# Optimization experiments

Measured on AMD Instinct MI355X. Metric: run time of the kernel, lower is better.

## Reference

```python
import math
import jax, jax.numpy as jnp
from jax import lax
import numpy as np

D_MODEL = 1024
BATCH = 8
SEQ = 2048
DEPTH = 1

PLE_DIM = 256
Q_BLOCK = 128

NSA_HEADS = 8
NSA_GROUPS = 2
NSA_HPG = NSA_HEADS // NSA_GROUPS
HEAD_DIM = 64
CMP_BLOCK = 32
CMP_STRIDE = 16
CMP_HIDDEN = 256
SEL_BLOCK = 64
SEL_TOPK = 8
WINDOW = 512
SEL_FORCE = 1.0e4

DIFF_HEADS = 4
DIFF_DH = 64
DIFF_VDIM = 2 * DIFF_DH

PEER_HEADS = 8
PEER_NKEYS = 128
PEER_NEXPERTS = PEER_NKEYS * PEER_NKEYS
PEER_DKEY = 256
PEER_TOPK = 16
PEER_CHUNK = 128

NSA_WIDTH = NSA_HEADS * HEAD_DIM
NSA_KV = NSA_GROUPS * HEAD_DIM
DIFF_QK = DIFF_HEADS * DIFF_DH
DIFF_WIDTH = DIFF_HEADS * DIFF_VDIM
IN_SPLITS = (NSA_WIDTH, 6 * NSA_KV, 3 * NSA_HEADS, 2 * DIFF_QK, 2 * DIFF_QK, DIFF_WIDTH, D_MODEL, D_MODEL)
IN_COLS = NSA_WIDTH + 6 * NSA_KV + 3 * NSA_HEADS + 4 * DIFF_QK + DIFF_WIDTH + 2 * D_MODEL

DEEPNORM_ALPHA = (2.0 * DEPTH) ** 0.25
DEEPNORM_BETA = (8.0 * DEPTH) ** -0.25
NEG = -1.0e30


def alibi_slopes(n):
    return jnp.exp2(-8.0 * jnp.arange(1, n + 1, dtype=jnp.float32) / n)


def layer_norm(x, g, b, eps=1e-5):
    xf = x.astype(jnp.float32)
    mu = jnp.mean(xf, axis=-1, keepdims=True)
    var = jnp.mean(jnp.square(xf - mu), axis=-1, keepdims=True)
    return ((xf - mu) * lax.rsqrt(var + eps) * g.astype(jnp.float32) + b.astype(jnp.float32)).astype(x.dtype)


def masked_softmax(s, mask):
    s = jnp.where(mask, s, NEG)
    m = jnp.max(s, axis=-1, keepdims=True)
    e = jnp.where(mask, jnp.exp(s - m), 0.0)
    return e / jnp.maximum(jnp.sum(e, axis=-1, keepdims=True), 1e-30)


def compress_kv(kv, pos_emb, w1, w2):
    S = kv.shape[2]
    nc = (S - CMP_BLOCK) // CMP_STRIDE + 1
    idx = jnp.arange(nc)[:, None] * CMP_STRIDE + jnp.arange(CMP_BLOCK)[None, :]
    blocks = kv[:, :, idx] + pos_emb
    flat = blocks.reshape(blocks.shape[:3] + (CMP_BLOCK * HEAD_DIM,))
    return jax.nn.gelu(flat @ w1, approximate=False) @ w2


def cmp_to_sel_weights(nc, n_sel):
    c0 = jnp.arange(nc)[:, None] * CMP_STRIDE
    s0 = jnp.arange(n_sel)[None, :] * SEL_BLOCK
    ov = jnp.minimum(c0 + CMP_BLOCK, s0 + SEL_BLOCK) - jnp.maximum(c0, s0)
    return jnp.clip(ov, 0, None).astype(jnp.float32) / CMP_BLOCK


def token_mixers(h, w_in, cmp_pos_k, cmp_pos_v, cmp_k_w1, cmp_k_w2, cmp_v_w1, cmp_v_w2,
                 lam_q1, lam_k1, lam_q2, lam_k2, diff_norm_g, w_branch_nsa, w_branch_diff, w_out, layer_idx):
    B, S, _ = h.shape
    dt = h.dtype
    f32 = jnp.float32
    nq = S // Q_BLOCK
    proj = h @ w_in
    cuts = np.cumsum(IN_SPLITS)[:-1].tolist()
    q_n, kv_n, g_n, q_d, k_d, v_d, gate_a, gate_b = jnp.split(proj, cuts, axis=-1)

    q_n = q_n.reshape(B, S, NSA_GROUPS, NSA_HPG, HEAD_DIM).transpose(0, 2, 3, 1, 4) * (HEAD_DIM ** -0.5)
    kv_n = kv_n.reshape(B, S, 6, NSA_GROUPS, HEAD_DIM).transpose(2, 0, 3, 1, 4)
    k_c, v_c, k_s, v_s, k_w, v_w = [kv_n[j] for j in range(6)]
    kc = compress_kv(k_c, cmp_pos_k, cmp_k_w1, cmp_k_w2)
    vc = compress_kv(v_c, cmp_pos_v, cmp_v_w1, cmp_v_w2)
    nc = kc.shape[2]
    c_end = jnp.arange(nc) * CMP_STRIDE + (CMP_BLOCK - 1)
    n_sel = S // SEL_BLOCK
    k_sel = min(SEL_TOPK, n_sel)
    sel_w = cmp_to_sel_weights(nc, n_sel)
    ks_blk = k_s.reshape(B, NSA_GROUPS, n_sel, SEL_BLOCK, HEAD_DIM)
    vs_blk = v_s.reshape(B, NSA_GROUPS, n_sel, SEL_BLOCK, HEAD_DIM)
    kw_pad = jnp.pad(k_w, ((0, 0), (0, 0), (WINDOW, 0), (0, 0)))
    vw_pad = jnp.pad(v_w, ((0, 0), (0, 0), (WINDOW, 0), (0, 0)))
    gates_n = jax.nn.sigmoid(g_n.reshape(B, nq, Q_BLOCK, NSA_GROUPS, NSA_HPG, 3)).transpose(1, 0, 3, 4, 2, 5)
    slopes_n = alibi_slopes(NSA_HEADS).reshape(NSA_GROUPS, NSA_HPG)[None, :, :, None, None]
    q_n_blk = jnp.moveaxis(q_n.reshape(B, NSA_GROUPS, NSA_HPG, nq, Q_BLOCK, HEAD_DIM), 3, 0)
    bi = jnp.arange(B)[:, None, None, None]
    gi = jnp.arange(NSA_GROUPS)[None, :, None, None]

    q_d = q_d.reshape(B, S, 2, DIFF_HEADS, DIFF_DH) * (DIFF_DH ** -0.5)
    k_d = k_d.reshape(B, S, 2, DIFF_HEADS, DIFF_DH)
    q1_blk = jnp.moveaxis(q_d[:, :, 0].transpose(0, 2, 1, 3).reshape(B, DIFF_HEADS, nq, Q_BLOCK, DIFF_DH), 2, 0)
    q2_blk = jnp.moveaxis(q_d[:, :, 1].transpose(0, 2, 1, 3).reshape(B, DIFF_HEADS, nq, Q_BLOCK, DIFF_DH), 2, 0)
    k1 = k_d[:, :, 0].transpose(0, 2, 1, 3)
    k2 = k_d[:, :, 1].transpose(0, 2, 1, 3)
    v_d = v_d.reshape(B, S, DIFF_HEADS, DIFF_VDIM).transpose(0, 2, 1, 3)
    lam_init = 0.8 - 0.6 * math.exp(-0.3 * layer_idx)
    lam = (jnp.exp(jnp.sum(lam_q1.astype(f32) * lam_k1.astype(f32)))
           - jnp.exp(jnp.sum(lam_q2.astype(f32) * lam_k2.astype(f32))) + lam_init)
    slopes_d = alibi_slopes(DIFF_HEADS)[None, :, None, None]
    key_pos = jnp.arange(S)
    norm_g = diff_norm_g.astype(f32)

    def block(args):
        i, qn, gn, qa, qb = args
        t = i * Q_BLOCK + jnp.arange(Q_BLOCK)
        dist_c = (t[:, None] - c_end[None, :]).astype(f32)
        s = jnp.einsum('bghqd,bgcd->bghqc', qn, kc).astype(f32) - slopes_n * dist_c
        p_cmp = masked_softmax(s, dist_c >= 0)
        o_cmp = jnp.einsum('bghqc,bgcd->bghqd', p_cmp.astype(dt), vc)
        imp = jnp.einsum('bghqc,cj->bgqj', p_cmp, sel_w)
        jb = jnp.arange(n_sel)[None, :]
        cur = (t // SEL_BLOCK)[:, None]
        allowed = jb * SEL_BLOCK <= t[:, None]
        forced = (jb == 0) | (jb == cur) | (jb == cur - 1)
        score = jnp.where(forced, SEL_FORCE, jnp.where(allowed, imp, -SEL_FORCE))
        _, sel = lax.top_k(score, k_sel)
        L = k_sel * SEL_BLOCK
        ks = ks_blk[bi, gi, sel].reshape(B, NSA_GROUPS, Q_BLOCK, L, HEAD_DIM)
        vs = vs_blk[bi, gi, sel].reshape(B, NSA_GROUPS, Q_BLOCK, L, HEAD_DIM)
        pos = (sel[..., None] * SEL_BLOCK + jnp.arange(SEL_BLOCK)).reshape(B, NSA_GROUPS, Q_BLOCK, L)
        dist_s = (t[None, None, :, None] - pos).astype(f32)[:, :, None]
        s = jnp.einsum('bghqd,bgqld->bghql', qn, ks).astype(f32) - slopes_n * dist_s
        o_slc = jnp.einsum('bghql,bgqld->bghqd', masked_softmax(s, dist_s >= 0).astype(dt), vs)
        kw = lax.dynamic_slice_in_dim(kw_pad, i * Q_BLOCK, WINDOW + Q_BLOCK, axis=2)
        vw = lax.dynamic_slice_in_dim(vw_pad, i * Q_BLOCK, WINDOW + Q_BLOCK, axis=2)
        wpos = i * Q_BLOCK - WINDOW + jnp.arange(WINDOW + Q_BLOCK)
        dist_w = t[:, None] - wpos[None, :]
        mask_w = (dist_w >= 0) & (dist_w < WINDOW) & (wpos[None, :] >= 0)
        s = jnp.einsum('bghqd,bgld->bghql', qn, kw).astype(f32) - slopes_n * dist_w.astype(f32)
        o_win = jnp.einsum('bghql,bgld->bghqd', masked_softmax(s, mask_w).astype(dt), vw)
        o_nsa = gn[..., 0:1] * o_cmp + gn[..., 1:2] * o_slc + gn[..., 2:3] * o_win
        o_nsa = o_nsa.transpose(0, 3, 1, 2, 4).reshape(B, Q_BLOCK, NSA_WIDTH)
        dist_d = (t[:, None] - key_pos[None, :]).astype(f32)
        mask_d = dist_d >= 0
        bias = -slopes_d * dist_d
        a1 = masked_softmax(jnp.einsum('bhqd,bhkd->bhqk', qa, k1).astype(f32) + bias, mask_d)
        a2 = masked_softmax(jnp.einsum('bhqd,bhkd->bhqk', qb, k2).astype(f32) + bias, mask_d)
        o = jnp.einsum('bhqk,bhkv->bhqv', (a1 - lam * a2).astype(dt), v_d).astype(f32)
        o = o * lax.rsqrt(jnp.mean(o * o, axis=-1, keepdims=True) + 1e-5) * norm_g * (1.0 - lam_init)
        o_diff = o.astype(dt).transpose(0, 2, 1, 3).reshape(B, Q_BLOCK, DIFF_WIDTH)
        return o_nsa, o_diff

    o_nsa, o_diff = lax.map(block, (jnp.arange(nq), q_n_blk, gates_n, q1_blk, q2_blk))
    o_nsa = jnp.moveaxis(o_nsa, 0, 1).reshape(B, S, NSA_WIDTH)
    o_diff = jnp.moveaxis(o_diff, 0, 1).reshape(B, S, DIFF_WIDTH)
    merged = (jax.nn.sigmoid(gate_a) * (o_nsa @ w_branch_nsa)
              + jax.nn.sigmoid(gate_b) * (o_diff @ w_branch_diff))
    return merged @ w_out


def peer_ffn(h, wq, subkeys1, subkeys2, u_tab, v_tab):
    B, S, D = h.shape
    f32 = jnp.float32
    q = (h @ wq).reshape(B, S, PEER_HEADS, 2, PEER_DKEY // 2)
    s1 = jnp.einsum('bshc,kc->bshk', q[:, :, :, 0], subkeys1).astype(f32)
    s2 = jnp.einsum('bshc,kc->bshk', q[:, :, :, 1], subkeys2).astype(f32)
    v1, i1 = lax.top_k(s1, PEER_TOPK)
    v2, i2 = lax.top_k(s2, PEER_TOPK)
    cand = (v1[..., :, None] + v2[..., None, :]).reshape(B, S, PEER_HEADS, PEER_TOPK * PEER_TOPK)
    cid = (i1[..., :, None] * PEER_NKEYS + i2[..., None, :]).reshape(B, S, PEER_HEADS, PEER_TOPK * PEER_TOPK)
    sc, pick = lax.top_k(cand, PEER_TOPK)
    eid = jnp.take_along_axis(cid, pick, axis=-1)
    g = jax.nn.softmax(sc, axis=-1).astype(h.dtype)
    n_chunk = (B * S) // PEER_CHUNK
    xs = h.reshape(n_chunk, PEER_CHUNK, D)
    es = eid.reshape(n_chunk, PEER_CHUNK, PEER_HEADS, PEER_TOPK)
    gs = g.reshape(n_chunk, PEER_CHUNK, PEER_HEADS, PEER_TOPK)

    def chunk(args):
        xc, ec, gc = args
        u = u_tab[ec]
        v = v_tab[ec]
        a = jax.nn.gelu(jnp.einsum('cd,chkd->chk', xc, u), approximate=False)
        return jnp.einsum('chk,chkd->cd', gc * a, v)

    return lax.map(chunk, (xs, es, gs)).reshape(B, S, D)


def setup_inputs(seed: int = 0) -> dict:
    key = jax.random.key(seed)
    ks = jax.random.split(key, 32)
    f32 = jnp.float32
    L = DEPTH

# ... rest of the reference not shown
```

## Files before the change

kernel.hip:

```cpp
#include <hip/hip_runtime.h>
#include <hip/hip_cooperative_groups.h>
#include <cstdio>
#include <cstring>
namespace cg = cooperative_groups;

#ifndef PHASE_MASK
#define PHASE_MASK 0x7ff
#endif
#ifndef REPEAT_MASK
#define REPEAT_MASK 0
#endif
#ifndef PROBE_SEL
#define PROBE_SEL 3
#endif
#ifndef EXTRA_SYNCS
#define EXTRA_SYNCS 0
#endif
#ifndef MULTI_LAUNCH
#define MULTI_LAUNCH 0
#endif

#define DI __device__ __forceinline__
typedef short bf16x8 __attribute__((ext_vector_type(8)));
typedef short s16x4 __attribute__((ext_vector_type(4)));
// ... 30 lines not shown

struct TJob { const float* src; bf16_t* dst; int ld, col0, ncols, npad, K, tile0; };
constexpr int MAXJOBS = 24;
struct Params {
  const float* in[28];
  float* out;
  unsigned char* ws;
  TJob jobs[MAXJOBS];
  int njobs, ntiles_t, ntiles_early, pad0, ph_lo, ph_hi;
};

DI unsigned pack2(float a, float b) { f32x2 v = {a, b}; return __builtin_bit_cast(unsigned, __builtin_convertvector(v, bf2_t)); }
DI bf16_t f2bf(float a) { return (bf16_t)(pack2(a, 0.f) & 0xffffu); }
DI float sigmoidf_(float x) { return __builtin_amdgcn_rcpf(1.f + __builtin_amdgcn_exp2f(-1.44269504f * x)); }
DI float geluf_(float x) { return 0.5f * x * (1.f + erff(x * 0.70710678118f)); }
DI float bflo(unsigned w) { return __uint_as_float(w << 16); }
DI float bfhi(unsigned w) { return __uint_as_float(w & 0xffff0000u); }
DI int crow_(int i, int h) { return (i & 3) + 8 * (i >> 2) + 4 * h; }
DI u32x4 cvt8(f32x4 a, f32x4 b) { u32x4 r; r[0] = pack2(a[0], a[1]); r[1] = pack2(a[2], a[3]); r[2] = pack2(b[0], b[1]); r[3] = pack2(b[2], b[3]); return r; }
DI f32x16 zero16() { f32x16 z; for (int i = 0; i < 16; ++i) z[i] = 0.f; return z; }

template <int TM, int TN, bool DEEP = true, class AL, class BL>
DI void gemm_kloop(f32x16 (&acc)[TM][TN], const int nk, AL aload, BL bload, unsigned char* smem) {
  constexpr int BM = 128 * TM, BN = 64 * TN;
  constexpr int STAGE = (BM + BN) * 144;
  const int tid = threadIdx.x, lane = tid & 63, w = tid >> 6, wr = w >> 1, wc = w & 1, l32 = lane & 31, h = lane >> 5;
  u32x4 ra0[2 * TM], rb0[TN], ra1[2 * TM], rb1[TN];
#define GLOAD(RA, RB, KT) { _Pragma("unroll") for (int i = 0; i < 2 * TM; ++i) { int c = tid + i * NTHR; RA[i] = aload(c >> 3, (c & 7) * 8, (KT)); } \
                            _Pragma("unroll") for (int i = 0; i < TN; ++i) { int c = tid + i * NTHR; RB[i] = bload(c >> 3, (c & 7) * 8, (KT)); } }
#define LSTORE(RA, RB, ST) { unsigned char* dA_ = smem + (ST) * STAGE; \
                            _Pragma("unroll") for (int i = 0; i < 2 * TM; ++i) { int c = tid + i * NTHR; *(u32x4*)(dA_ + (c >> 3) * 144 + (c & 7) * 16) = RA[i]; } \
                            _Pragma("unroll") for (int i = 0; i < TN; ++i) { int c = tid + i * NTHR; *(u32x4*)(dA_ + BM * 144 + (c >> 3) * 144 + (c & 7) * 16) = RB[i]; } }
#define COMPUTE(ST) { const unsigned char* sA = smem + (ST) * STAGE; const unsigned char* sB = sA + BM * 144; \
    _Pragma("unroll") for (int ks = 0; ks < 4; ++ks) { bf16x8 a[TM], b[TN]; \
      _Pragma("unroll") for (int tm = 0; tm < TM; ++tm) a[tm] = *(const bf16x8*)(sA + (wr * TM * 32 + tm * 32 + l32) * 144 + (ks * 2 + h) * 16); \
      _Pragma("unroll") for (int tn = 0; tn < TN; ++tn) b[tn] = *(const bf16x8*)(sB + (wc * TN * 32 + tn * 32 + l32) * 144 + (ks * 2 + h) * 16); \
      _Pragma("unroll") for (int tm = 0; tm < TM; ++tm) _Pragma("unroll") for (int tn = 0; tn < TN; ++tn) acc[tm][tn] = MFMA(a[tm], b[tn], acc[tm][tn]); } }
  if (!DEEP) {
    GLOAD(ra0, rb0, 0);
    __syncthreads();
    LSTORE(ra0, rb0, 0);
    __syncthreads();
    for (int kt = 0; kt < nk; ++kt) {
      const int cur = kt & 1;
      if (kt + 1 < nk) GLOAD(ra0, rb0, kt + 1);
      COMPUTE(cur);
      if (kt + 1 < nk) LSTORE(ra0, rb0, cur ^ 1);
      __syncthreads();
    }
    return;
  }
  GLOAD(ra0, rb0, 0);
  if (nk > 1) GLOAD(ra1, rb1, 1);
  __syncthreads();
  LSTORE(ra0, rb0, 0);
  __syncthreads();
  for (int kt = 0; kt < nk; kt += 2) {
    if (kt + 2 < nk) GLOAD(ra0, rb0, kt + 2);
    COMPUTE(0);
    if (kt + 1 < nk) LSTORE(ra1, rb1, 1);
    __syncthreads();
    if (kt + 1 >= nk) break;
    if (kt + 3 < nk) GLOAD(ra1, rb1, kt + 3);
    COMPUTE(1);
    if (kt + 2 < nk) LSTORE(ra0, rb0, 0);
    __syncthreads();
  }
#undef GLOAD
#undef LSTORE
#undef COMPUTE
}
template <int TM, int TN, class F>
DI void gemm_epi(f32x16 (&acc)[TM][TN], F f) {
  const int tid = threadIdx.x, lane = tid & 63, w = tid >> 6, wr = w >> 1, wc = w & 1, l32 = lane & 31, h = lane >> 5;
#pragma unroll
  for (int tm = 0; tm < TM; ++tm)
#pragma unroll
    for (int tn = 0; tn < TN; ++tn)
#pragma unroll
      for (int g = 0; g < 4; ++g)
        f(wr * TM * 32 + tm * 32 + 8 * g + 4 * h, wc * TN * 32 + tn * 32 + l32, acc[tm][tn][4 * g], acc[tm][tn][4 * g + 1], acc[tm][tn][4 * g + 2], acc[tm][tn][4 * g + 3]);
}
template <int TM, int TN, class F>
DI void gemm_epi_rows(f32x16 (&acc)[TM][TN], unsigned char* smem, F f) {
  const int tid = threadIdx.x, lane = tid & 63, w = tid >> 6, wr = w >> 1, wc = w & 1, l32 = lane & 31, h = lane >> 5;
  constexpr int RS = TN * 32 + 4;
  float* st = (float*)smem + w * (32 * RS);
#pragma unroll
  for (int tm = 0; tm < TM; ++tm) {
#pragma unroll
    for (int tn = 0; tn < TN; ++tn)
#pragma unroll
      for (int i = 0; i < 16; ++i) st[crow_(i, h) * RS + tn * 32 + l32] = acc[tm][tn][i];
    __builtin_amdgcn_s_waitcnt(0xc07f);
    constexpr int C4 = TN * 8;
#pragma unroll
    for (int i = 0; i < (32 * C4) / 64; ++i) {
      const int idx = i * 64 + lane, row = idx / C4, c4 = idx % C4;
      const f32x4 v = *(const f32x4*)(st + row * RS + c4 * 4);
      f(wr * TM * 32 + tm * 32 + row, wc * TN * 32 + c4 * 4, v);
    }
    __builtin_amdgcn_s_waitcnt(0xc07f);
  }
}
template <int TM, int TN, class F>
DI void gemm_epi_cols(f32x16 (&acc)[TM][TN], unsigned char* smem, F f) {
  const int tid = threadIdx.x, lane = tid & 63, w = tid >> 6, wr = w >> 1, wc = w & 1, l32 = lane & 31, h = lane >> 5;
  constexpr int RS = TN * 32 + 4;
  float* st = (float*)smem + w * (32 * RS);
#pragma unroll
  for (int tm = 0; tm < TM; ++tm) {
#pragma unroll
    for (int tn = 0; tn < TN; ++tn)
#pragma unroll
      for (int i = 0; i < 16; ++i) st[crow_(i, h) * RS + tn * 32 + l32] = acc[tm][tn][i];
    __builtin_amdgcn_s_waitcnt(0xc07f);
#pragma unroll
    for (int i = 0; i < TN * 2; ++i) {
      const int idx = i * 64 + lane, col = idx % (TN * 32), rg = idx / (TN * 32);
      float v[8];
#pragma unroll
      for (int r = 0; r < 8; ++r) v[r] = st[(rg * 8 + r) * RS + col];
      f(wr * TM * 32 + tm * 32 + rg * 8, wc * TN * 32 + col, v);
    }
    __builtin_amdgcn_s_waitcnt(0xc07f);
  }
}
template <int TM, int TN>
DI void zero_acc(f32x16 (&acc)[TM][TN]) {
#pragma unroll
  for (int a = 0; a < TM; ++a)
#pragma unroll
    for (int b = 0; b < TN; ++b) acc[a][b] = zero16();
}
DI u32x4 ldg16(const bf16_t* p) { return *(const u32x4*)p; }

DI void transpose_tile(const Params& P, int tile, unsigned char* smem) {
  const int tid = threadIdx.x;
  float* tl = (float*)smem;
  int j = 0;
  while (j + 1 < P.njobs && P.jobs[j + 1].tile0 <= tile) ++j;
  const float* src = P.jobs[j].src; bf16_t* dst = P.jobs[j].dst;
  const int ld = P.jobs[j].ld, col0 = P.jobs[j].col0, ncols = P.jobs[j].ncols, K = P.jobs[j].K;
  const int lt = tile - P.jobs[j].tile0, nkt = K >> 6, nt = lt / nkt, k0 = (lt - nt * nkt) << 6;
  __syncthreads();
#pragma unroll
  for (int i = 0; i < 8; ++i) {
    int idx = tid + i * NTHR, kk = idx >> 6, nn = idx & 63, n = nt * 64 + nn;
    tl[kk * 65 + nn] = (n < ncols) ? src[(size_t)(k0 + kk) * ld + col0 + n] : 0.f;
  }
  __syncthreads();
#pragma unroll
  for (int i = 0; i < 4; ++i) {
    int idx = tid + i * NTHR, nn = idx >> 5, kp = idx & 31;
    *(unsigned*)(dst + (size_t)(nt * 64 + nn) * K + k0 + kp * 2) = pack2(tl[(kp * 2) * 65 + nn], tl[(kp * 2 + 1) * 65 + nn]);
  }
}
DI void phase_prep(const Params& P, unsigned char* smem) {
  const int tid = threadIdx.x;
  for (int tile = blockIdx.x; tile < P.ntiles_early; tile += gridDim.x) transpose_tile(P, tile, smem);
  {
    const float* x = P.in[0]; bf16_t* xb = (bf16_t*)(P.ws + WS_XB);
    for (size_t i = (size_t)blockIdx.x * NTHR + tid; i < (size_t)T * DM / 8; i += (size_t)gridDim.x * NTHR) {
      f32x4 a = *(const f32x4*)(x + i * 8), b = *(const f32x4*)(x + i * 8 + 4);
      *(u32x4*)(xb + i * 8) = cvt8(a, b);
    }
    for (int i = blockIdx.x * NTHR + tid; i < 2 * 16384 / 8; i += gridDim.x * NTHR) {
      const int which = i >> 11, e = (i & 2047) * 8;
      const float* s = P.in[20 + which] + e;
      *(u32x4*)((bf16_t*)(P.ws + (which ? SM_SK2 : SM_SK1)) + e) = cvt8(*(const f32x4*)s, *(const f32x4*)(s + 4));
    }
  }
  if (blockIdx.x < 16) {
    const int which = tid >> 8, n = tid & 255, kb = blockIdx.x * 128;
    const float* pos = P.in[3 + which]; const float* w1 = P.in[which ? 7 : 5];
    float s = 0.f;
    for (int k = kb; k < kb + 128; ++k) s += pos[k] * w1[(size_t)k * 256 + n];
    ((float*)(P.ws + SM_CBIAS))[blockIdx.x * 512 + tid] = s;
  }
  if (blockIdx.x == 16 && tid == 0) {
    float a = 0.f, b = 0.f;
    for (int i = 0; i < 64; ++i) { a += P.in[9][i] * P.in[10][i]; b += P.in[11][i] * P.in[12][i]; }
    *(float*)(P.ws + SM_LAM) = expf(a) - expf(b) + 0.2f;
  }
}

DI void phase_inproj(const Params& P, unsigned char* smem) {
  const bf16_t* xb = (const bf16_t*)(P.ws + WS_XB);
  const bf16_t* wt = (const bf16_t*)(P.ws + WS_WINR);
  bf16_t* proj = (bf16_t*)(P.ws + R_PROJ);
  bf16_t* vT = (bf16_t*)(P.ws + R_VT);
  const int wc = (threadIdx.x >> 6) & 1;
  for (int tile = blockIdx.x; tile < 64 * 12; tile += gridDim.x) {
    const int mt = tile / 12, nt = tile - mt * 12;
    const int m0 = mt * 256, n0 = nt * 256;
    f32x16 acc[2][4]; zero_acc(acc);
    gemm_kloop<2, 4, false>(acc, 16,
      [&](int r, int ko, int kt) { return ldg16(xb + (size_t)(m0 + r) * DM + kt * 64 + ko); },
      [&](int r, int ko, int kt) { return ldg16(wt + (size_t)min(n0 + r, 2943) * DM + kt * 64 + ko); }, smem);
    const int seg = nt * 2 + wc;
    if (seg < 17) {
      const float sc = (seg < 4 || (seg >= 8 && seg < 12)) ? 0.125f : 1.f;
      const bool sg = (seg == 16);
      gemm_epi_rows<2, 4>(acc, smem, [&](int m, int n, f32x4 v) {
        if (sg) { v[0] = sigmoidf_(v[0]); v[1] = sigmoidf_(v[1]); v[2] = sigmoidf_(v[2]); v[3] = sigmoidf_(v[3]); }
        else v *= sc;
        u32x2 o = {pack2(v[0], v[1]), pack2(v[2], v[3])};
        *(u32x2*)(proj + (size_t)(m0 + m) * PJ + n0 + n) = o;
      });
    } else if (seg < 23) {
      gemm_epi_cols<2, 4>(acc, smem, [&](int m, int n, const float (&v)[8]) {
        const int mm = m0 + m, b = mm >> 11, sq = mm & 2047, c = n0 + n - 2176;
        u32x4 o = {pack2(v[0], v[1]), pack2(v[2], v[3]), pack2(v[4], v[5]), pack2(v[6], v[7])};
        *(u32x4*)(vT + ((size_t)(b * 768 + c) * SEQ + sq)) = o;
      });
    }
  }
}

DI void cmp1_tile(const Params& P, int tile, unsigned char* smem) {
  const bf16_t* proj = (const bf16_t*)(P.ws + R_PROJ);
  bf16_t* hid = (bf16_t*)(P.ws + R_HID);
  const float* cb = (const float*)(P.ws + SM_CBIAS);
  {
    const int which = tile >> 4, mt = (tile >> 1) & 7, nt = tile & 1;
    const bf16_t* w1 = (const bf16_t*)(P.ws + (which ? WS_CW1V : WS_CW1K));
    const int colbase = which ? 896 : 512;
    f32x16 acc[2][2]; zero_acc(acc);
    gemm_kloop<2, 2>(acc, 32,
      [&](int r, int ko, int kt) {
        const int m = mt * 256 + r, bg = m >> 7, c = min(m & 127, 126), b = bg >> 1, g = bg & 1;
        return ldg16(proj + (size_t)(b * SEQ + c * 16 + kt) * PJ + colbase + g * 64 + ko); },
      [&](int r, int ko, int kt) { return ldg16(w1 + (size_t)(nt * 128 + r) * 2048 + kt * 64 + ko); }, smem);
    gemm_epi_rows<2, 2>(acc, smem, [&](int m, int n, f32x4 v) {
      const int nn = nt * 128 + n;
      f32x4 bias = {0.f, 0.f, 0.f, 0.f};
#pragma unroll
      for (int j = 0; j < 16; ++j) bias += *(const f32x4*)(cb + j * 512 + which * 256 + nn);
      v += bias;
      u32x2 o = {pack2(geluf_(v[0]), geluf_(v[1])), pack2(geluf_(v[2]), geluf_(v[3]))};
      *(u32x2*)(hid + ((size_t)which * 2048 + mt * 256 + m) * 256 + nn) = o;
    });
  }
}
DI void phase_cmp2(const Params& P, unsigned char* smem) {
  const bf16_t* hid = (const bf16_t*)(P.ws + R_HID);
  bf16_t* kc = (bf16_t*)(P.ws + R_KC);
  bf16_t* vcT = (bf16_t*)(P.ws + R_VCT);
  for (int tile = blockIdx.x; tile < 16; tile += gridDim.x) {
    const int which = tile >> 3, mt = tile & 7;
    const bf16_t* w2 = (const bf16_t*)(P.ws + (which ? SM_CW2V : SM_CW2K));
    f32x16 acc[2][1]; zero_acc(acc);
    gemm_kloop<2, 1>(acc, 4,
      [&](int r, int ko, int kt) { return ldg16(hid + ((size_t)which * 2048 + mt * 256 + r) * 256 + kt * 64 + ko); },
      [&](int r, int ko, int kt) { return ldg16(w2 + (size_t)r * 256 + kt * 64 + ko); }, smem);
    gemm_epi<2, 1>(acc, [&](int m, int n, float v0, float v1, float v2, float v3) {
      const int mm = mt * 256 + m, bg = mm >> 7, c = mm & 127;
      if (which == 0) {
        bf16_t* d = kc + ((size_t)bg * 128 + c) * 64 + n;
        d[0] = f2bf(v0); d[64] = f2bf(v1); d[128] = f2bf(v2); d[192] = f2bf(v3);
      } else {
        u32x2 v = {pack2(v0, v1), pack2(v2, v3)};
        *(u32x2*)(vcT + ((size_t)bg * 64 + n) * 128 + c) = v;
      }
    });
  }
}

DI int crow(int i, int h) { return (i & 3) + 8 * (i >> 2) + 4 * h; }
DI bf16x8 pack8(const f32x16& x, int s) {
  u32x4 p;
  p[0] = pack2(x[8 * s + 0], x[8 * s + 1]); p[1] = pack2(x[8 * s + 2], x[8 * s + 3]);
  p[2] = pack2(x[8 * s + 4], x[8 * s + 5]); p[3] = pack2(x[8 * s + 6], x[8 * s + 7]);
  return __builtin_bit_cast(bf16x8, p);
}
DI void qk64(f32x16* s, const unsigned char* sK, int rstride, const bf16x8 (&q)[4], int l32, int h) {
#pragma unroll
  for (int kt = 0; kt < 2; ++kt) {
    s[kt] = zero16();
#pragma unroll
    for (int ks = 0; ks < 4; ++ks) {
      bf16x8 a = *(const bf16x8*)(sK + (kt * 32 + l32) * rstride + (ks * 2 + h) * 16);
      s[kt] = MFMA(a, q[ks], s[kt]);
    }
  }
}
template <int NDV>
DI void pv64(f32x16 (&o)[NDV], const f32x16* p, const unsigned char* sV, int rstride, int kofs, int l32, int h) {
#pragma unroll
  for (int ks = 0; ks < 4; ++ks) {
    bf16x8 pb = pack8(p[ks >> 1], ks & 1);
#pragma unroll
    for (int dvt = 0; dvt < NDV; ++dvt) {
      const unsigned char* r = sV + (dvt * 32 + l32) * rstride + (kofs + ks * 16 + 4 * h) * 2;
      s16x4 lo = *(const s16x4*)r, hi = *(const s16x4*)(r + 16);
      bf16x8 a = __builtin_shufflevector(lo, hi, 0, 1, 2, 3, 4, 5, 6, 7);
      o[dvt] = MFMA(a, pb, o[dvt]);
    }
  }
}
template <int NDV>
DI void softmax64(f32x16 (&s)[2], float& m, float& l, f32x16 (&o)[NDV], int t, int kbase, float slope2, bool masked, bool sel, int hi, int h) {
  const float c0 = slope2 * (float)(kbase + 4 * h);
#pragma unroll
  for (int kt = 0; kt < 2; ++kt)
#pragma unroll
    for (int i = 0; i < 16; ++i) {
      const int K = kt * 32 + (i & 3) + 8 * (i >> 2);
      s[kt][i] = fmaf(s[kt][i], 1.44269504f, fmaf(slope2, (float)K, c0));
    }
  if (masked) {
    const int tr = t - kbase - 4 * h;
    const unsigned hie = sel ? (unsigned)hi : 0u;
#pragma unroll
    for (int kt = 0; kt < 2; ++kt)
#pragma unroll
      for (int i = 0; i < 16; ++i) {
        const int K = kt * 32 + (i & 3) + 8 * (i >> 2);
        s[kt][i] = ((unsigned)(tr - K) < hie) ? s[kt][i] : NEGBIG;
      }
  }
  float mx = NEGBIG;
#pragma unroll
  for (int kt = 0; kt < 2; ++kt)
#pragma unroll
    for (int i = 0; i < 16; ++i) mx = fmaxf(mx, s[kt][i]);
  mx = fmaxf(mx, __shfl_xor(mx, 32));
  const bool need = mx > m + 8.f;
  if (__builtin_amdgcn_ballot_w64(need) != 0ull) {
    const float mn = need ? mx : m;
    const float alpha = __builtin_amdgcn_exp2f(m - mn);
    l *= alpha;
#pragma unroll
    for (int d = 0; d < NDV; ++d) o[d] *= alpha;
    m = mn;
  }
  float ls = 0.f;
#pragma unroll
  for (int kt = 0; kt < 2; ++kt)
#pragma unroll
    for (int i = 0; i < 16; ++i) {
      const float pv = __builtin_amdgcn_exp2f(s[kt][i] - m);
      s[kt][i] = pv; ls += pv;
    }
  l += ls;
}

DI void nsa_item(const Params& P, int item, unsigned char* smem) {
  const int tid = threadIdx.x, lane = tid & 63, w = __builtin_amdgcn_readfirstlane(tid >> 6), l32 = lane & 31, h = lane >> 5;
  const int qb = item & 31, bg = item >> 5, b = bg >> 1, g = bg & 1;
  const int hw = w & 3, qt = w >> 2, head = g * 4 + hw;
  const int q64 = qt * 32 + l32, t = qb * 64 + q64;
  const size_t token = (size_t)b * SEQ + t;
  const float slope = exp2f(-(float)(head + 1));
  const float slope2 = slope * 1.44269504f;
  const bf16_t* proj = (const bf16_t*)(P.ws + R_PROJ);
  const bf16_t* vT = (const bf16_t*)(P.ws + R_VT);
  unsigned char* sK = smem;
  unsigned char* sV = smem + 18432;
  float* imp = (float*)(smem + 36864);
  unsigned* umask = (unsigned*)(smem + 36864 + 8448);

  bf16x8 q[4];
#pragma unroll
  for (int ks = 0; ks < 4; ++ks) q[ks] = *(const bf16x8*)(proj + token * PJ + head * 64 + ks * 16 + h * 8);
  const float g0 = __uint_as_float((unsigned)proj[token * PJ + 2048 + head * 3 + 0] << 16);
  const float g1 = __uint_as_float((unsigned)proj[token * PJ + 2048 + head * 3 + 1] << 16);
  const float g2 = __uint_as_float((unsigned)proj[token * PJ + 2048 + head * 3 + 2] << 16);

  __syncthreads();
  for (int i = tid; i < 64 * 33; i += NTHR) imp[i] = 0.f;
  if (tid == 0) *umask = 0u;
  {
    const bf16_t* kc = (const bf16_t*)(P.ws + R_KC) + (size_t)bg * 128 * 64;
    const bf16_t* vc = (const bf16_t*)(P.ws + R_VCT) + (size_t)bg * 64 * 128;
#pragma unroll
    for (int i = 0; i < 2; ++i) {
      int c = tid + i * NTHR;
      *(u32x4*)(sK + (c >> 3) * 144 + (c & 7) * 16) = ldg16(kc + (c >> 3) * 64 + (c & 7) * 8);
      *(u32x4*)(sV + (c >> 4) * 272 + (c & 15) * 16) = ldg16(vc + (c >> 4) * 128 + (c & 15) * 8);
    }
  }
  __syncthreads();
  f32x16 comb[2];
  {
    f32x16 sc[4];
    qk64(sc, sK, 144, q, l32, h);
    qk64(sc + 2, sK + 64 * 144, 144, q, l32, h);
    float mx = NEGBIG;
#pragma unroll
    for (int kt = 0; kt < 4; ++kt)
#pragma unroll
      for (int i = 0; i < 16; ++i) {
        const int c = kt * 32 + crow(i, h);
        const int dist = t - (c * 16 + 31);
        const float r = (dist >= 0) ? sc[kt][i] - slope * (float)dist : NEGBIG;
        sc[kt][i] = r;
        mx = fmaxf(mx, r);
      }
    mx = fmaxf(mx, __shfl_xor(mx, 32));
    float ls = 0.f;
#pragma unroll
    for (int kt = 0; kt < 4; ++kt)
#pragma unroll
      for (int i = 0; i < 16; ++i) {
        const float r = (sc[kt][i] > -1.0e29f) ? __expf(sc[kt][i] - mx) : 0.f;
        sc[kt][i] = r;
        ls += r;
      }
    ls += __shfl_xor(ls, 32);
    const float inv = 1.f / fmaxf(ls, 1.0e-30f);
#pragma unroll
    for (int kt = 0; kt < 4; ++kt)
#pragma unroll
      for (int gq = 0; gq < 4; ++gq) {
        const float p0 = sc[kt][4 * gq] * inv, p1 = sc[kt][4 * gq + 1] * inv, p2 = sc[kt][4 * gq + 2] * inv, p3 = sc[kt][4 * gq + 3] * inv;
        sc[kt][4 * gq] = p0; sc[kt][4 * gq + 1] = p1; sc[kt][4 * gq + 2] = p2; sc[kt][4 * gq + 3] = p3;
        const int j = 8 * kt + 2 * gq + h;
        const float sp = 0.5f * p3;
        atomicAdd(&imp[q64 * 33 + j], p0 + p1 + p2 + sp);
        atomicAdd(&imp[q64 * 33 + j + 1], sp);
      }
    f32x16 o[2]; o[0] = zero16(); o[1] = zero16();
    pv64<2>(o, sc, sV, 272, 0, l32, h);
    pv64<2>(o, sc + 2, sV, 272, 64, l32, h);
    comb[0] = o[0] * g0; comb[1] = o[1] * g0;
  }
  __syncthreads();
  const int cur = qb;
  unsigned mask = 1u | (1u << cur) | (cur >= 1 ? (1u << (cur - 1)) : 0u);
  {
    float tv[5]; int ti[5];
#pragma unroll
    for (int k = 0; k < 5; ++k) { tv[k] = -1.f; ti[k] = -1; }
    for (int j = 1; j <= cur - 2; ++j) {
      float v = imp[q64 * 33 + j]; int vi = j;
#pragma unroll
      for (int k = 0; k < 5; ++k) {
        const bool gt = v > tv[k];
        const float nv = gt ? tv[k] : v; const int ni = gt ? ti[k] : vi;
        tv[k] = gt ? v : tv[k]; ti[k] = gt ? vi : ti[k];
        v = nv; vi = ni;
      }
    }
#pragma unroll
    for (int k = 0; k < 5; ++k) if (ti[k] >= 0) mask |= (1u << ti[k]);
  }
  {
    unsigned um = mask;
#pragma unroll
    for (int off = 32; off >= 1; off >>= 1) um |= (unsigned)__shfl_xor((int)um, off);
    if (lane == 0) atomicOr(umask, um);
  }
  __syncthreads();
  const unsigned un = *umask;
#pragma unroll 1
  for (int br = 0; br < 2; ++br) {
    const int kcol = (br == 0 ? 640 : 768) + g * 64;
    const int vrow = (br == 0 ? 0 : 128) + g * 64;
    const int j0 = (br == 0) ? 0 : max(0, cur - 8);
    const int hi = (br == 0) ? 0x7fffffff : 512;
    const unsigned upto = (cur >= 31) ? 0xffffffffu : ((2u << cur) - 1u);
    unsigned tmask = (br == 0) ? (un & upto) : (upto & ~((1u << j0) - 1u));
    float m = MINIT, l = 0.f;
    f32x16 o[2]; o[0] = zero16(); o[1] = zero16();
    const int lr = tid >> 3, lpart = tid & 7;
    const bf16_t* kbase = proj + ((size_t)b * SEQ + lr) * PJ + kcol + lpart * 8;
    const bf16_t* vbase = vT + ((size_t)(b * 768 + vrow + lr) * SEQ + lpart * 8);
    u32x4 rk, rv;
    int j = __builtin_ctz(tmask); tmask &= tmask - 1;
    rk = ldg16(kbase + (size_t)j * 64 * PJ); rv = ldg16(vbase + j * 64);
    __syncthreads();
    *(u32x4*)(sK + lr * 144 + lpart * 16) = rk; *(u32x4*)(sK + 9216 + lr * 144 + lpart * 16) = rv;
    __syncthreads();
    int st = 0;
#pragma unroll 1
    while (true) {
      const bool more = (tmask != 0u);
      int jn = 0;
      if (more) { jn = __builtin_ctz(tmask); tmask &= tmask - 1; rk = ldg16(kbase + (size_t)jn * 64 * PJ); rv = ldg16(vbase + jn * 64); }
      const unsigned char* cK = sK + st * 18432;
      f32x16 sc2[2];
      qk64(sc2, cK, 144, q, l32, h);
      const bool sel = (br == 0) ? (((mask >> j) & 1u) != 0u) : true;
      const int tw0 = qb * 64 + qt * 32;
      const bool fast = (br == 0) ? (j < cur && __builtin_amdgcn_ballot_w64(!sel) == 0ull)
                                  : (j * 64 + 63 <= tw0 && j * 64 >= tw0 + 31 - 511);
      softmax64<2>(sc2, m, l, o, t, j * 64, slope2, !fast, sel, hi, h);
      pv64<2>(o, sc2, cK + 9216, 144, 0, l32, h);
      if (!more) break;
      unsigned char* nK = sK + (st ^ 1) * 18432;
      *(u32x4*)(nK + lr * 144 + lpart * 16) = rk; *(u32x4*)(nK + 9216 + lr * 144 + lpart * 16) = rv;
      __syncthreads();
      st ^= 1; j = jn;
    }
    l += __shfl_xor(l, 32);
    const float scl = (br == 0 ? g1 : g2) / fmaxf(l, 1.0e-30f);
    comb[0] += o[0] * scl; comb[1] += o[1] * scl;
  }
  bf16_t* on = (bf16_t*)(P.ws + R_ONSA) + token * 512 + head * 64;
#pragma unroll
  for (int dvt = 0; dvt < 2; ++dvt)
#pragma unroll
    for (int gq = 0; gq < 4; ++gq) {
      u32x2 v = {pack2(comb[dvt][4 * gq], comb[dvt][4 * gq + 1]), pack2(comb[dvt][4 * gq + 2], comb[dvt][4 * gq + 3])};
      *(u32x2*)(on + dvt * 32 + 8 * gq + 4 * h) = v;
    }
}

DI void diff_item(const Params& P, int item, unsigned char* smem) {
  const int tid = threadIdx.x, lane = tid & 63, w = __builtin_amdgcn_readfirstlane(tid >> 6), l32 = lane & 31, h = lane >> 5;
  const int qb = item & 15, bh = item >> 4, b = bh >> 2, head = bh & 3;
  const int map = w >> 2, qt = w & 3;
  const int t = qb * 128 + qt * 32 + l32;
  const size_t token = (size_t)b * SEQ + t;
  const float slope2 = exp2f(-2.f * (float)(head + 1)) * 1.44269504f;
  const bf16_t* proj = (const bf16_t*)(P.ws + R_PROJ);
  const bf16_t* vT = (const bf16_t*)(P.ws + R_VT);
  unsigned char* sK1 = smem; unsigned char* sK2 = smem + 9216; unsigned char* sV = smem + 18432;
  bf16x8 q[4];
#pragma unroll
  for (int ks = 0; ks < 4; ++ks) q[ks] = *(const bf16x8*)(proj + token * PJ + 1024 + map * 256 + head * 64 + ks * 16 + h * 8);
  float m = MINIT, l = 0.f;
  f32x16 o[4];
#pragma unroll
  for (int d = 0; d < 4; ++d) o[d] = zero16();
  const int tmax_w = qb * 128 + qt * 32 + 31;
  const int lr = tid >> 3, lpart = tid & 7;
  const bf16_t* kbase = proj + ((size_t)b * SEQ + lr) * PJ + 1536 + head * 64 + lpart * 8;
  const bf16_t* vbase0 = vT + ((size_t)(b * 768 + 256 + head * 128 + lr) * SEQ + lpart * 8);
  const bf16_t* vbase1 = vbase0 + (size_t)64 * SEQ;
  const int nj = 2 * qb + 2;
  u32x4 rk1, rk2, rv0, rv1;
  rk1 = ldg16(kbase); rk2 = ldg16(kbase + 256); rv0 = ldg16(vbase0); rv1 = ldg16(vbase1);
  __syncthreads();
  *(u32x4*)(sK1 + lr * 144 + lpart * 16) = rk1; *(u32x4*)(sK2 + lr * 144 + lpart * 16) = rk2;
  *(u32x4*)(sV + lr * 144 + lpart * 16) = rv0; *(u32x4*)(sV + (64 + lr) * 144 + lpart * 16) = rv1;
  __syncthreads();
#pragma unroll 1
  for (int j = 0; j < nj; ++j) {
    const int st = j & 1;
    const bool more = (j + 1 < nj);
    if (more) {
      const size_t ko = (size_t)(j + 1) * 64 * PJ; const int vo = (j + 1) * 64;
      rk1 = ldg16(kbase + ko); rk2 = ldg16(kbase + ko + 256); rv0 = ldg16(vbase0 + vo); rv1 = ldg16(vbase1 + vo);
    }
    if (j * 64 <= tmax_w) {
      const unsigned char* base = smem + st * 36864;
      f32x16 sc2[2];
      qk64(sc2, base + (map ? 9216 : 0), 144, q, l32, h);
      softmax64<4>(sc2, m, l, o, t, j * 64, slope2, !(j * 64 + 63 <= tmax_w - 31), true, 0x7fffffff, h);
      pv64<4>(o, sc2, base + 18432, 144, 0, l32, h);
    }
    if (more) {
      unsigned char* nb = smem + (st ^ 1) * 36864;
      *(u32x4*)(nb + lr * 144 + lpart * 16) = rk1; *(u32x4*)(nb + 9216 + lr * 144 + lpart * 16) = rk2;
      *(u32x4*)(nb + 18432 + lr * 144 + lpart * 16) = rv0; *(u32x4*)(nb + 18432 + (64 + lr) * 144 + lpart * 16) = rv1;
    }
    __syncthreads();
  }
  l += __shfl_xor(l, 32);
  const float inv = 1.f / fmaxf(l, 1.0e-30f);
  __syncthreads();
  float* ex = (float*)smem;
  if (map == 1) {
#pragma unroll
    for (int d = 0; d < 4; ++d)
#pragma unroll
      for (int i = 0; i < 16; ++i) ex[(qt * 64 + d * 16 + i) * 64 + lane] = o[d][i] * inv;
  }
  __syncthreads();
  if (map == 0) {
    const float lam = __uint_as_float(__hip_atomic_load((const unsigned*)(P.ws + SM_LAM), __ATOMIC_RELAXED, __HIP_MEMORY_SCOPE_AGENT));
    float ss = 0.f;
#pragma unroll
    for (int d = 0; d < 4; ++d)
#pragma unroll
      for (int i = 0; i < 16; ++i) {
        const float v = o[d][i] * inv - lam * ex[(qt * 64 + d * 16 + i) * 64 + lane];
        o[d][i] = v; ss += v * v;
      }
    ss += __shfl_xor(ss, 32);
    const float r = rsqrtf(ss * (1.f / 128.f) + 1.0e-5f) * 0.8f;
    const float* ng = P.in[13];
    bf16_t* od = (bf16_t*)(P.ws + R_ODIFF) + token * 512 + head * 128;
#pragma unroll
    for (int d = 0; d < 4; ++d)
#pragma unroll
      for (int gq = 0; gq < 4; ++gq) {
        const int dv = d * 32 + 8 * gq + 4 * h;
        const f32x4 gg = *(const f32x4*)(ng + dv);
        u32x2 v = {pack2(o[d][4 * gq] * r * gg[0], o[d][4 * gq + 1] * r * gg[1]), pack2(o[d][4 * gq + 2] * r * gg[2], o[d][4 * gq + 3] * r * gg[3])};
        *(u32x2*)(od + dv) = v;
      }
  }
}

DI void fp8_conv_item(const Params& P, int item);
#ifndef ATTN_SEL
#define ATTN_SEL 3
#endif
DI void phase_queue(const Params& P, unsigned char* smem, unsigned* qctr, const bool dyn) {
  const int ng = (P.ntiles_t - P.ntiles_early + 7) >> 3;
  const int nm = 512 + ng;
  const int total = 32 + 512 + nm;
  volatile int* sidx = (volatile int*)(smem + LDS_GEMM + 32);
  int idx = blockIdx.x;
  while (true) {
    if (dyn) {
      __syncthreads();
      if (threadIdx.x == 0) *sidx = (int)__hip_atomic_fetch_add(qctr, 1u, __ATOMIC_RELAXED, __HIP_MEMORY_SCOPE_AGENT);
      __syncthreads();
      idx = *sidx;
    }
    if (idx >= total) break;
    if (idx < 32) cmp1_tile(P, idx, smem);
    else {
      const int j = idx - 32;
      int kind, it;
      if (j < 1024) { kind = j & 1; it = j >> 1; } else { kind = 1; it = j - 512; }
      if (kind == 0) {
        if (ATTN_SEL & 1) { const int bh = it & 31, qb = 15 - (it >> 5); diff_item(P, bh * 16 + qb, smem); }
      } else if (it < 512) fp8_conv_item(P, it);
      else {
        const int t0 = P.ntiles_early + (it - 512) * 8;
        for (int tt = t0; tt < min(t0 + 8, P.ntiles_t); ++tt) transpose_tile(P, tt, smem);
      }
    }
    if (!dyn) idx += gridDim.x;
  }
}
DI void phase_nsa(const Params& P, unsigned char* smem) {
  if (ATTN_SEL & 2) {
#pragma unroll 1
    for (int i2 = blockIdx.x; i2 < 512; i2 += gridDim.x) {
      const int bg = i2 & 15, qb = (i2 < 256) ? 31 - (i2 >> 4) : (i2 >> 4) - 16;
      nsa_item(P, bg * 32 + qb, smem);
    }
  }
}

DI void phase_merge(const Params& P, unsigned char* smem) {
  const bf16_t* xb = (const bf16_t*)(P.ws + WS_XB);
  const bf16_t* wg = (const bf16_t*)(P.ws + WS_WGATE);
  const bf16_t* wbn = (const bf16_t*)(P.ws + WS_WBN);
  const bf16_t* wbd = (const bf16_t*)(P.ws + WS_WBD);
  const bf16_t* onsa = (const bf16_t*)(P.ws + R_ONSA);
  const bf16_t* odiff = (const bf16_t*)(P.ws + R_ODIFF);
  bf16_t* merged = (bf16_t*)(P.ws + R_MERGED);
#pragma unroll 1
  for (int tile = blockIdx.x; tile < 64 * 8; tile += gridDim.x) {
    const int mt = tile >> 3, nt = tile & 7, m0 = mt * 256, n0 = nt * 128;
    unsigned resp[2][2][8];
    unsigned gp[2][2][8];
    f32x16 va[2][2];
#pragma unroll
    for (int br = 0; br < 2; ++br) {
      zero_acc(va);
      const bf16_t* wgb = wg + (size_t)br * 1024 * DM;
      gemm_kloop<2, 2, false>(va, 16,
        [&](int r, int ko, int kt) { return ldg16(xb + (size_t)(m0 + r) * DM + kt * 64 + ko); },
        [&](int r, int ko, int kt) { return ldg16(wgb + (size_t)(n0 + r) * DM + kt * 64 + ko); }, smem);
#pragma unroll
      for (int tm = 0; tm < 2; ++tm)
#pragma unroll
        for (int tn = 0; tn < 2; ++tn)
#pragma unroll
          for (int i = 0; i < 8; ++i) gp[tm][tn][i] = pack2(sigmoidf_(va[tm][tn][2 * i]), sigmoidf_(va[tm][tn][2 * i + 1]));
      zero_acc(va);
      const bf16_t* oa = br ? odiff : onsa; const bf16_t* wb = br ? wbd : wbn;
      gemm_kloop<2, 2, false>(va, 8,
        [&](int r, int ko, int kt) { return ldg16(oa + (size_t)(m0 + r) * 512 + kt * 64 + ko); },
        [&](int r, int ko, int kt) { return ldg16(wb + (size_t)(n0 + r) * 512 + kt * 64 + ko); }, smem);
#pragma unroll
      for (int tm = 0; tm < 2; ++tm)
#pragma unroll
        for (int tn = 0; tn < 2; ++tn)
#pragma unroll
          for (int i = 0; i < 8; ++i) {
            const float p0 = bflo(gp[tm][tn][i]) * va[tm][tn][2 * i], p1 = bfhi(gp[tm][tn][i]) * va[tm][tn][2 * i + 1];
            if (br == 0) resp[tm][tn][i] = pack2(p0, p1);
            else { va[tm][tn][2 * i] = bflo(resp[tm][tn][i]) + p0; va[tm][tn][2 * i + 1] = bfhi(resp[tm][tn][i]) + p1; }
          }
    }
    gemm_epi_rows<2, 2>(va, smem, [&](int m, int n, f32x4 v) {
      u32x2 o = {pack2(v[0], v[1]), pack2(v[2], v[3])};
      *(u32x2*)(merged + (size_t)(m0 + m) * DM + n0 + n) = o;
    });
  }
}
DI void phase_outproj(const Params& P, unsigned char* smem) {
  const bf16_t* merged = (const bf16_t*)(P.ws + R_MERGED);
  const bf16_t* wo = (const bf16_t*)(P.ws + WS_WOUT);
  const float* x = P.in[0];
  for (int tile = blockIdx.x; tile < 64 * 8; tile += gridDim.x) {
    const int mt = tile >> 3, nt = tile & 7, m0 = mt * 256, n0 = nt * 128;
    f32x16 acc[2][2]; zero_acc(acc);
    gemm_kloop<2, 2>(acc, 16,
      [&](int r, int ko, int kt) { return ldg16(merged + (size_t)(m0 + r) * DM + kt * 64 + ko); },
      [&](int r, int ko, int kt) { return ldg16(wo + (size_t)(n0 + r) * DM + kt * 64 + ko); }, smem);
    gemm_epi_rows<2, 2>(acc, smem, [&](int m, int n, f32x4 v) {
      const size_t o = (size_t)(m0 + m) * DM + n0 + n;
      const f32x4 xv = *(const f32x4*)(x + o);
      *(f32x4*)(P.out + o) = xv * LN_ALPHA + v;
    });
  }
}
DI float wave_sum(float v) {
#pragma unroll
  for (int off = 32; off >= 1; off >>= 1) v += __shfl_xor(v, off);
  return v;
}
DI void phase_ln1(const Params& P) {
  const int tid = threadIdx.x, lane = tid & 63, w = tid >> 6;
  const float* gam = P.in[17]; const float* bet = P.in[18];
  bf16_t* hb = (bf16_t*)(P.ws + WS_XB);
  for (int row = blockIdx.x * 8 + w; row < T; row += gridDim.x * 8) {
    const float* r = P.out + (size_t)row * DM;
    float* wr_ = P.out + (size_t)row * DM;
    f32x4 v[4];
    v[0] = *(const f32x4*)(r + lane * 8); v[1] = *(const f32x4*)(r + lane * 8 + 4); v[2] = *(const f32x4*)(r + 512 + lane * 8); v[3] = *(const f32x4*)(r + 512 + lane * 8 + 4);
    float s = 0.f;
#pragma unroll
    for (int i = 0; i < 4; ++i) s += v[i][0] + v[i][1] + v[i][2] + v[i][3];
    const float mu = wave_sum(s) * (1.f / 1024.f);
    float ss = 0.f;
#pragma unroll
    for (int i = 0; i < 4; ++i)
#pragma unroll
      for (int k = 0; k < 4; ++k) { const float d = v[i][k] - mu; ss += d * d; }
    const float rs = rsqrtf(wave_sum(ss) * (1.f / 1024.f) + 1.0e-5f);
#pragma unroll
    for (int i = 0; i < 4; ++i) {
      const int c = (i >> 1) * 512 + lane * 8 + (i & 1) * 4;
      const f32x4 gg = *(const f32x4*)(gam + c), bb = *(const f32x4*)(bet + c);
#pragma unroll
      for (int k = 0; k < 4; ++k) v[i][k] = (v[i][k] - mu) * rs * gg[k] + bb[k];
      *(f32x4*)(wr_ + c) = v[i];
    }
    *(u32x4*)(hb + (size_t)row * DM + lane * 8) = cvt8(v[0], v[1]);
    *(u32x4*)(hb + (size_t)row * DM + 512 + lane * 8) = cvt8(v[2], v[3]);
  }
}

DI void fp8_conv_item(const Params& P, int item) {
  const int tid = threadIdx.x, lane = tid & 63, w = tid >> 6;
  for (int rr_ = 0; rr_ < 8; ++rr_) {
    const int row = item * 64 + w * 8 + rr_;
    const int which = row >> 14, rr = row & 16383;
    const float* sp = P.in[22 + which] + (size_t)rr * DM + lane * 16;
    f32x4 a[4];
#pragma unroll
    for (int i = 0; i < 4; ++i) a[i] = *(const f32x4*)(sp + i * 4);
    float mx = 0.f;
#pragma unroll
    for (int i = 0; i < 4; ++i)
#pragma unroll
      for (int k = 0; k < 4; ++k) mx = fmaxf(mx, fabsf(a[i][k]));
#pragma unroll
    for (int off = 32; off >= 1; off >>= 1) mx = fmaxf(mx, __shfl_xor(mx, off));
    const float sc = mx > 0.f ? 256.f / mx : 1.f;
    u32x4 o;
#pragma unroll
    for (int i = 0; i < 4; ++i) {
      int wd = 0;
      wd = __builtin_amdgcn_cvt_pk_fp8_f32(a[i][0] * sc, a[i][1] * sc, wd, false);
      wd = __builtin_amdgcn_cvt_pk_fp8_f32(a[i][2] * sc, a[i][3] * sc, wd, true);
      o[i] = (unsigned)wd;
    }
    *(u32x4*)(P.ws + (which ? R_VB8 : R_UB8) + (size_t)rr * 1024 + lane * 16) = o;
    if (lane == 0) ((float*)(P.ws + R_USC))[row] = mx > 0.f ? mx * (1.f / 256.f) : 1.f;
  }
}

DI void bubble16(float (&tv)[16], float v) {
#pragma unroll
  for (int k = 0; k < 16; ++k) { const float hi = fmaxf(tv[k], v); v = fminf(tv[k], v); tv[k] = hi; }
}
DI void ce_desc(float& a, float& b) { const float hi = fmaxf(a, b), lo = fminf(a, b); a = hi; b = lo; }
DI void bitonic_merge16_desc(float (&v)[16]) {
#pragma unroll
  for (int j = 8; j > 0; j >>= 1)
#pragma unroll
    for (int i = 0; i < 16; ++i) { const int l = i ^ j; if (l > i) ce_desc(v[i], v[l]); }
}
DI void sort16_desc(float (&v)[16]) {
#pragma unroll
  for (int k = 2; k <= 16; k <<= 1)
#pragma unroll
    for (int j = k >> 1; j > 0; j >>= 1)
#pragma unroll
      for (int i = 0; i < 16; ++i) { const int l = i ^ j; if (l > i) { if ((i & k) == 0) ce_desc(v[i], v[l]); else ce_desc(v[l], v[i]); } }
}
DI void merge_top16(float (&tv)[16], const float (&nv)[16]) {
#pragma unroll
  for (int i = 0; i < 16; ++i) tv[i] = fmaxf(tv[i], nv[15 - i]);
  bitonic_merge16_desc(tv);
}
DI void phase_route(const Params& P, unsigned char* smem) {
  const int tid = threadIdx.x, lane = tid & 63, w = tid >> 6, l32 = lane & 31, h = lane >> 5;
  const bf16_t* hb = (const bf16_t*)(P.ws + WS_XB);
  const bf16_t* wq = (const bf16_t*)(P.ws + WS_WQ);
  u32x2* rec = (u32x2*)(P.ws + R_EID);
  unsigned char* idxb = smem + 110592 + tid * 32;
  for (int tile = blockIdx.x; tile < 64 * 8; tile += gridDim.x) {
    const int mt = tile >> 3, hd = tile & 7, m0 = mt * 256;
    float top[2][16];
#pragma unroll
    for (int half = 0; half < 2; ++half) {
      const int n0 = hd * 256 + half * 128;
      f32x16 acc[2][2]; zero_acc(acc);
      gemm_kloop<2, 2>(acc, 16,
        [&](int r, int ko, int kt) { return ldg16(hb + (size_t)(m0 + r) * DM + kt * 64 + ko); },
        [&](int r, int ko, int kt) { return ldg16(wq + (size_t)(n0 + r) * DM + kt * 64 + ko); }, smem);
      gemm_epi<2, 2>(acc, [&](int m, int n, float v0, float v1, float v2, float v3) {
        bf16_t* d = (bf16_t*)smem + m * 136 + n;
        d[0] = f2bf(v0); d[136] = f2bf(v1); d[272] = f2bf(v2); d[408] = f2bf(v3);
      });
      {
        const bf16_t* sk = (const bf16_t*)(P.ws + (half ? SM_SK2 : SM_SK1));
#pragma unroll
        for (int i = 0; i < 4; ++i) {
          const int c = tid + i * NTHR;
          *(u32x4*)(smem + 69632 + (c >> 4) * 272 + (c & 15) * 16) = ldg16(sk + (c >> 4) * 128 + (c & 15) * 8);
        }
      }
      __syncthreads();
      float tv[16];
#pragma unroll
      for (int k = 0; k < 16; ++k) tv[k] = -3.0e38f;
#pragma unroll 1
      for (int ktp = 0; ktp < 2; ++ktp) {
        f32x16 st[2]; st[0] = zero16(); st[1] = zero16();
#pragma unroll 2
        for (int ks = 0; ks < 8; ++ks) {
          const bf16x8 qf = *(const bf16x8*)(smem + (w * 32 + l32) * 272 + (ks * 2 + h) * 16);
#pragma unroll
          for (int kk = 0; kk < 2; ++kk) {
            const bf16x8 a = *(const bf16x8*)(smem + 69632 + ((ktp * 2 + kk) * 32 + l32) * 272 + (ks * 2 + h) * 16);
            st[kk] = MFMA(a, qf, st[kk]);
          }
        }
#pragma unroll
        for (int kk = 0; kk < 2; ++kk) {
          float gsort[16];
#pragma unroll
          for (int i = 0; i < 16; ++i) {
            const unsigned key = (unsigned)((ktp * 2 + kk) * 32 + crow(i, h));
            gsort[i] = __uint_as_float((__float_as_uint(st[kk][i]) & ~127u) | key);
          }
          sort16_desc(gsort);
          merge_top16(tv, gsort);
        }
      }
      float pv[16];
#pragma unroll
      for (int k = 0; k < 16; ++k) pv[k] = __shfl_xor(tv[k], 32);
      merge_top16(tv, pv);
#pragma unroll
      for (int k = 0; k < 16; ++k) top[half][k] = tv[k];
    }
#pragma unroll
// ... 410 lines not shown
```

Before: 1.360 ms.

## Vectorize softmax with packed f32x2 ops and drop diff-attention double buffering

Rewrites the ALiBi bias, max reduction and exp/sum loops in softmax64 to use two-wide float vectors, so the compiler can emit packed FP32 instructions. Separately, the differential-attention loop no longer double-buffers K/V tiles through registers and LDS. Each tile is now loaded and stored synchronously between two barriers, which shrinks the LDS footprint and register pressure. The cost is that global load latency is no longer overlapped with compute.

```diff
diff --git a/kernel.hip b/kernel.hip
--- a/kernel.hip
+++ b/kernel.hip
@@ -356,12 +356,18 @@
 template <int NDV>
 DI void softmax64(f32x16 (&s)[2], float& m, float& l, f32x16 (&o)[NDV], int t, int kbase, float slope2, bool masked, bool sel, int hi, int h) {
   const float c0 = slope2 * (float)(kbase + 4 * h);
+  const f32x2 B0 = {0.f, slope2}, B1 = {2.f * slope2, 3.f * slope2};
+  const f32x2 L2 = {1.44269504f, 1.44269504f};
 #pragma unroll
   for (int kt = 0; kt < 2; ++kt)
 #pragma unroll
-    for (int i = 0; i < 16; ++i) {
-      const int K = kt * 32 + (i & 3) + 8 * (i >> 2);
-      s[kt][i] = fmaf(s[kt][i], 1.44269504f, fmaf(slope2, (float)K, c0));
+    for (int g = 0; g < 4; ++g) {
+      const float A = fmaf(slope2, (float)(kt * 32 + 8 * g), c0);
+      const f32x2 Av = {A, A};
+      f32x2 v0 = {s[kt][4 * g], s[kt][4 * g + 1]}, v1 = {s[kt][4 * g + 2], s[kt][4 * g + 3]};
+      v0 = __builtin_elementwise_fma(v0, L2, Av + B0);
+      v1 = __builtin_elementwise_fma(v1, L2, Av + B1);
+      s[kt][4 * g] = v0[0]; s[kt][4 * g + 1] = v0[1]; s[kt][4 * g + 2] = v1[0]; s[kt][4 * g + 3] = v1[1];
     }
   if (masked) {
     const int tr = t - kbase - 4 * h;
@@ -378,7 +384,7 @@
 #pragma unroll
   for (int kt = 0; kt < 2; ++kt)
 #pragma unroll
-    for (int i = 0; i < 16; ++i) mx = fmaxf(mx, s[kt][i]);
+    for (int i = 0; i < 16; i += 2) mx = fmaxf(fmaxf(s[kt][i], s[kt][i + 1]), mx);
   mx = fmaxf(mx, __shfl_xor(mx, 32));
   const bool need = mx > m + 8.f;
   if (__builtin_amdgcn_ballot_w64(need) != 0ull) {
@@ -389,15 +395,18 @@
     for (int d = 0; d < NDV; ++d) o[d] *= alpha;
     m = mn;
   }
-  float ls = 0.f;
+  const f32x2 mv = {m, m};
+  f32x2 ls2 = {0.f, 0.f};
 #pragma unroll
   for (int kt = 0; kt < 2; ++kt)
 #pragma unroll
-    for (int i = 0; i < 16; ++i) {
-      const float pv = __builtin_amdgcn_exp2f(s[kt][i] - m);
-      s[kt][i] = pv; ls += pv;
-    }
-  l += ls;
+    for (int i = 0; i < 16; i += 2) {
+      const f32x2 d = f32x2{s[kt][i], s[kt][i + 1]} - mv;
+      const f32x2 e = {__builtin_amdgcn_exp2f(d[0]), __builtin_amdgcn_exp2f(d[1])};
+      s[kt][i] = e[0]; s[kt][i + 1] = e[1];
+      ls2 += e;
+    }
+  l += ls2[0] + ls2[1];
 }
 
 DI void nsa_item(const Params& P, int item, unsigned char* smem) {
@@ -585,33 +594,22 @@
   const bf16_t* vbase0 = vT + ((size_t)(b * 768 + 256 + head * 128 + lr) * SEQ + lpart * 8);
   const bf16_t* vbase1 = vbase0 + (size_t)64 * SEQ;
   const int nj = 2 * qb + 2;
-  u32x4 rk1, rk2, rv0, rv1;
-  rk1 = ldg16(kbase); rk2 = ldg16(kbase + 256); rv0 = ldg16(vbase0); rv1 = ldg16(vbase1);
-  __syncthreads();
-  *(u32x4*)(sK1 + lr * 144 + lpart * 16) = rk1; *(u32x4*)(sK2 + lr * 144 + lpart * 16) = rk2;
-  *(u32x4*)(sV + lr * 144 + lpart * 16) = rv0; *(u32x4*)(sV + (64 + lr) * 144 + lpart * 16) = rv1;
-  __syncthreads();
 #pragma unroll 1
   for (int j = 0; j < nj; ++j) {
-    const int st = j & 1;
-    const bool more = (j + 1 < nj);
-    if (more) {
-      const size_t ko = (size_t)(j + 1) * 64 * PJ; const int vo = (j + 1) * 64;
-      rk1 = ldg16(kbase + ko); rk2 = ldg16(kbase + ko + 256); rv0 = ldg16(vbase0 + vo); rv1 = ldg16(vbase1 + vo);
-    }
+    __syncthreads();
+    {
+      const size_t ko = (size_t)j * 64 * PJ; const int vo = j * 64;
+      const u32x4 rk1 = ldg16(kbase + ko), rk2 = ldg16(kbase + ko + 256), rv0 = ldg16(vbase0 + vo), rv1 = ldg16(vbase1 + vo);
+      *(u32x4*)(sK1 + lr * 144 + lpart * 16) = rk1; *(u32x4*)(sK2 + lr * 144 + lpart * 16) = rk2;
+      *(u32x4*)(sV + lr * 144 + lpart * 16) = rv0; *(u32x4*)(sV + (64 + lr) * 144 + lpart * 16) = rv1;
+    }
+    __syncthreads();
     if (j * 64 <= tmax_w) {
-      const unsigned char* base = smem + st * 36864;
       f32x16 sc2[2];
-      qk64(sc2, base + (map ? 9216 : 0), 144, q, l32, h);
+      qk64(sc2, map ? sK2 : sK1, 144, q, l32, h);
       softmax64<4>(sc2, m, l, o, t, j * 64, slope2, !(j * 64 + 63 <= tmax_w - 31), true, 0x7fffffff, h);
-      pv64<4>(o, sc2, base + 18432, 144, 0, l32, h);
-    }
-    if (more) {
-      unsigned char* nb = smem + (st ^ 1) * 36864;
-      *(u32x4*)(nb + lr * 144 + lpart * 16) = rk1; *(u32x4*)(nb + 9216 + lr * 144 + lpart * 16) = rk2;
-      *(u32x4*)(nb + 18432 + lr * 144 + lpart * 16) = rv0; *(u32x4*)(nb + 18432 + (64 + lr) * 144 + lpart * 16) = rv1;
-    }
-    __syncthreads();
+      pv64<4>(o, sc2, sV, 144, 0, l32, h);
+    }
   }
   l += __shfl_xor(l, 32);
   const float inv = 1.f / fmaxf(l, 1.0e-30f);
```

Result: no change. 1.348 ms (-0.9%).
